# Optimization experiments

Hardware: AMD Instinct MI355X
Metric: run time of the kernel (lower is better)

The kernel has to match this reference:

```python
import math
import jax, jax.numpy as jnp
from jax import lax
import numpy as np

D_MODEL = 1024
BATCH = 16
SEQ = 2048
DEPTH = 1
DEC_BATCH = 128
DEC_SEQ = 8
PAST_LEN = 8192
PAGE_SIZE = 128

N_MEM = 256
GLA_HEADS = 4
GLA_DV = D_MODEL // (2 * GLA_HEADS)
GLA_DK = GLA_DV // 2
GLA_GATE_RANK = 16
GLA_TAU = 16.0
GLA_CHUNK = 64
MLA_HEADS = 8
MLA_V = D_MODEL // (2 * MLA_HEADS)
MLA_NOPE = MLA_V
MLA_ROPE = MLA_V // 2
MLA_Q_RANK = 3 * D_MODEL // 8
MLA_KV_RANK = D_MODEL // 4
ROPE_THETA = 10000.0
Q_BLOCK = 128
X_HEADS = 4
X_DIM = D_MODEL // 8
D_FF = 4 * D_MODEL
EPS = 1e-6

GLA_WIDTH = GLA_HEADS * GLA_DV
MLA_WIDTH = MLA_HEADS * MLA_V
MIX_WIDTH = GLA_WIDTH + MLA_WIDTH
IN_SIZES = (GLA_HEADS * GLA_DK, GLA_HEADS * GLA_DK, GLA_WIDTH, GLA_WIDTH, GLA_GATE_RANK,
            MLA_Q_RANK, MLA_KV_RANK, MLA_ROPE)
SPLIT_POINTS = tuple(int(v) for v in np.cumsum(IN_SIZES)[:-1])
D_IN = sum(IN_SIZES)
MLA_SCALE = (MLA_NOPE + MLA_ROPE) ** -0.5


def rms_norm(x, g):
    xf = x.astype(jnp.float32)
    y = xf * lax.rsqrt(jnp.mean(xf * xf, axis=-1, keepdims=True) + EPS)
    return (y * g.astype(jnp.float32)).astype(x.dtype)


def rope(x, pos):
    half = x.shape[-1] // 2
    inv = ROPE_THETA ** (-jnp.arange(half, dtype=jnp.float32) / half)
    ang = pos.astype(jnp.float32)[:, None] * inv[None, :]
    cos = jnp.cos(ang)[None, :, None, :]
    sin = jnp.sin(ang)[None, :, None, :]
    xf = x.astype(jnp.float32)
    x1, x2 = xf[..., :half], xf[..., half:]
    return jnp.concatenate([x1 * cos - x2 * sin, x2 * cos + x1 * sin], axis=-1).astype(x.dtype)


def gla_recurrence(q, k, v, log_a, s0):
    B, T = q.shape[:2]
    c = math.gcd(T, GLA_CHUNK)
    n = T // c

    def to_chunks(t):
        return jnp.moveaxis(t.reshape(B, n, c, *t.shape[2:]), 1, 0).astype(jnp.float32)

    qc, kc, vc, ac = to_chunks(q), to_chunks(k), to_chunks(v), to_chunks(log_a)
    causal = jnp.tril(jnp.ones((c, c), dtype=bool))[None, :, :, None, None]

    def step(s, inp):
        qi, ki, vi, ai = inp
        b = jnp.cumsum(ai, axis=1)
        o_inter = jnp.einsum('bthk,bhkv->bthv', qi * jnp.exp(b), s)
        diff = jnp.where(causal, b[:, :, None] - b[:, None, :], -jnp.inf)
        att = jnp.einsum('bthk,bshk,btshk->bhts', qi, ki, jnp.exp(diff))
        o_intra = jnp.einsum('bhts,bshv->bthv', att, vi)
        b_last = b[:, -1]
        s_new = s * jnp.exp(b_last)[..., None] + jnp.einsum(
            'bshk,bshv->bhkv', ki * jnp.exp(b_last[:, None] - b), vi)
        return s_new, o_inter + o_intra

    s_fin, o = lax.scan(step, s0.astype(jnp.float32), (qc, kc, vc, ac))
    o = jnp.moveaxis(o, 0, 1).reshape(B, T, GLA_HEADS, GLA_DV)
    return o, s_fin


def mix_inputs(h, pos, lp):
    B, T, _ = h.shape
    z = h @ lp['w_in']
    q, k, v, r, a, qa, kva, kpe = jnp.split(z, SPLIT_POINTS, axis=-1)
    q = q.reshape(B, T, GLA_HEADS, GLA_DK) * (GLA_DK ** -0.5)
    k = k.reshape(B, T, GLA_HEADS, GLA_DK)
    v = v.reshape(B, T, GLA_HEADS, GLA_DV)
    gate_pre = (a @ lp['w_gla_a2'] + lp['b_gla_a']).astype(jnp.float32)
    log_a = (jax.nn.log_sigmoid(gate_pre) / GLA_TAU).reshape(B, T, GLA_HEADS, GLA_DK)
    qf = (rms_norm(qa, lp['g_mla_qa']) @ lp['w_mla_qb']).reshape(B, T, MLA_HEADS, MLA_NOPE + MLA_ROPE)
    qn = rms_norm(qf[..., :MLA_NOPE], lp['g_q_nope'])
    qp = rope(rms_norm(qf[..., MLA_NOPE:], lp['g_q_rope']), pos)
    ckv = rms_norm(kva, lp['g_mla_kva'])
    kp = rope(rms_norm(kpe, lp['g_k_rope'])[:, :, None, :], pos)[:, :, 0]
    return (q, k, v, r, log_a), (qn, qp, ckv, kp)


def mla_decompress(ckv, lp):
    B, S, _ = ckv.shape
    kv = (ckv @ lp['w_mla_kvb']).reshape(B, S, MLA_HEADS, MLA_NOPE + MLA_V)
    kn = rms_norm(kv[..., :MLA_NOPE], lp['g_k_nope'])
    return kn, kv[..., MLA_NOPE:]


def mla_scores(qn, qp, kn, kp):
    s = jnp.einsum('bthd,bshd->bhts', qn, kn) + jnp.einsum('bthd,bsd->bhts', qp, kp)
    return s.astype(jnp.float32) * MLA_SCALE


def mla_prompt_attention(qn, qp, kn, kp, v):
    B, T = qn.shape[:2]
    qb = math.gcd(T, Q_BLOCK)
    nb = T // qb
    qn_b = qn.reshape(B, nb, qb, MLA_HEADS, MLA_NOPE).swapaxes(0, 1)
    qp_b = qp.reshape(B, nb, qb, MLA_HEADS, MLA_ROPE).swapaxes(0, 1)
    kpos = jnp.arange(T)

    def block(args):
        i, qn_i, qp_i = args
        s = mla_scores(qn_i, qp_i, kn, kp)
        qpos = i * qb + jnp.arange(qb)
        s = jnp.where(kpos[None, :] <= qpos[:, None], s, -jnp.inf)
        p = jax.nn.softmax(s, axis=-1).astype(v.dtype)
        return jnp.einsum('bhts,bshd->bthd', p, v)

    o = lax.map(block, (jnp.arange(nb), qn_b, qp_b))
    return o.swapaxes(0, 1).reshape(B, T, MLA_HEADS, MLA_V)


def online_update(carry, s, v):
    m, l, acc = carry
    m_new = jnp.maximum(m, jnp.max(s, axis=-1))
    corr = jnp.exp(m - m_new)
    p = jnp.exp(s - m_new[..., None])
    l = l * corr + jnp.sum(p, axis=-1)
    acc = acc * corr[..., None] + jnp.einsum('bhts,bshd->bhtd', p, v.astype(jnp.float32))
    return (m_new, l, acc)


def mla_sample_attention(qn, qp, ckv_new, kp_new, pool_ckv, pool_kpe, page_table, lp):
    B, T = qn.shape[:2]
    carry = (jnp.full((B, MLA_HEADS, T), -jnp.inf, jnp.float32),
             jnp.zeros((B, MLA_HEADS, T), jnp.float32),
             jnp.zeros((B, MLA_HEADS, T, MLA_V), jnp.float32))

    def page_step(c, pages):
        ckv = pool_ckv[pages]
        kp = pool_kpe[pages]
        kn, v = mla_decompress(ckv, lp)
        return online_update(c, mla_scores(qn, qp, kn, kp), v), None

    carry, _ = lax.scan(page_step, carry, page_table.T)
    kn, v = mla_decompress(ckv_new, lp)
    s = mla_scores(qn, qp, kn, kp_new)
    s = jnp.where(jnp.tril(jnp.ones((T, T), dtype=bool)), s, -jnp.inf)
    m, l, acc = online_update(carry, s, v)
    o = acc / l[..., None]
    return o.transpose(0, 2, 1, 3).astype(qn.dtype)


def mix_output(o_gla, r, o_mla, lp):
    B, T = r.shape[:2]
    og = rms_norm(o_gla.astype(r.dtype), lp['g_gla_o']).reshape(B, T, GLA_WIDTH) * jax.nn.silu(r)
    om = o_mla.reshape(B, T, MLA_WIDTH)
    return jnp.concatenate([og, om], axis=-1) @ lp['w_out']


def memory_kv(mem, lp):
    B, N, _ = mem.shape
    m = rms_norm(mem, lp['g_mem'])
    k = rms_norm((m @ lp['w_xk']).reshape(B, N, X_HEADS, X_DIM), lp['g_xk'])
    v = (m @ lp['w_xv']).reshape(B, N, X_HEADS, X_DIM)
    return k, v


def cross_attend(h, mk, mv, lp):
    B, T, _ = h.shape
    q = rms_norm((h @ lp['w_xq']).reshape(B, T, X_HEADS, X_DIM), lp['g_xq'])
    s = jnp.einsum('bthd,bnhd->bhtn', q, mk).astype(jnp.float32) * (X_DIM ** -0.5)
    p = jax.nn.softmax(s, axis=-1).astype(mv.dtype)
    o = jnp.einsum('bhtn,bnhd->bthd', p, mv).reshape(B, T, X_HEADS * X_DIM)
    return o @ lp['w_xo']


def ffn(h, lp):
    u = jnp.maximum(h @ lp['w_ff1'], 0)
    return (u * u) @ lp['w_ff2']


def prompt_layer(x, mem, lp):
    B, T, _ = x.shape
    pos = jnp.arange(T)
    h = rms_norm(x, lp['g_mix'])
    (q, k, v, r, log_a), (qn, qp, ckv, kp) = mix_inputs(h, pos, lp)
    s0 = jnp.zeros((B, GLA_HEADS, GLA_DK, GLA_DV), jnp.float32)
    o_gla, s_gla = gla_recurrence(q, k, v, log_a, s0)
    kn, vm = mla_decompress(ckv, lp)
    o_mla = mla_prompt_attention(qn, qp, kn, kp, vm)
    x = x + mix_output(o_gla, r, o_mla, lp)
    mk, mv = memory_kv(mem, lp)
    x = x + cross_attend(rms_norm(x, lp['g_x']), mk, mv, lp)
    x = x + ffn(rms_norm(x, lp['g_ff']), lp)
    return x, ckv, kp, mk, mv, s_gla.astype(x.dtype)


def sample_layer(x, pool_ckv, pool_kpe, page_table, mk, mv, s_prev, lp):
    B, T, _ = x.shape
    pos = PAST_LEN + jnp.arange(T)
    h = rms_norm(x, lp['g_mix'])
    (q, k, v, r, log_a), (qn, qp, ckv, kp) = mix_inputs(h, pos, lp)
    o_gla, s_gla = gla_recurrence(q, k, v, log_a, s_prev)
    o_mla = mla_sample_attention(qn, qp, ckv, kp, pool_ckv, pool_kpe, page_table, lp)
    x = x + mix_output(o_gla, r, o_mla, lp)
    x = x + cross_attend(rms_norm(x, lp['g_x']), mk, mv, lp)
    x = x + ffn(rms_norm(x, lp['g_ff']), lp)
    return x, ckv, kp, s_gla.astype(x.dtype)


def setup_inputs(seed: int = 0) -> dict:
    key = jax.random.key(seed)
    ks = iter(jax.random.split(key, 48))

    def nrm(shape, scale=1.0):
        return jax.random.normal(next(ks), shape, jnp.float32) * scale

    def gain(n):
        return 1.0 + nrm((DEPTH, n), 0.02)

    def lin(fi, fo):
        return nrm((DEPTH, fi, fo), fi ** -0.5)

    n_pages = PAST_LEN // PAGE_SIZE
    n_used = DEC_BATCH * n_pages
    n_pool = n_used + n_used // 4
    x_prompt = nrm((BATCH, SEQ, D_MODEL))
    x_sample = nrm((DEC_BATCH, DEC_SEQ, D_MODEL))
    mem_prompt = nrm((BATCH, N_MEM, D_MODEL))
    cache_ckv = nrm((DEPTH, n_pool, PAGE_SIZE, MLA_KV_RANK))
    cache_kpe = nrm((DEPTH, n_pool, PAGE_SIZE, MLA_ROPE))
    cache_mem_k = nrm((DEPTH, DEC_BATCH, N_MEM, X_HEADS, X_DIM))
    cache_mem_v = nrm((DEPTH, DEC_BATCH, N_MEM, X_HEADS, X_DIM))
    state_gla = nrm((DEPTH, DEC_BATCH, GLA_HEADS, GLA_DK, GLA_DV), 0.5)
    page_table = jax.random.permutation(next(ks), n_pool)[:n_used].reshape(DEC_BATCH, n_pages).astype(jnp.int32)
    return {
        'x_prompt': x_prompt, 'x_sample': x_sample, 'mem_prompt': mem_prompt,
        'cache_ckv': cache_ckv, 'cache_kpe': cache_kpe,
        'cache_mem_k': cache_mem_k, 'cache_mem_v': cache_mem_v,
        'state_gla': state_gla, 'page_table': page_table,
        'g_mix': gain(D_MODEL), 'w_in': lin(D_MODEL, D_IN),
        'w_gla_a2': lin(GLA_GATE_RANK, GLA_HEADS * GLA_DK), 'b_gla_a': nrm((DEPTH, GLA_HEADS * GLA_DK), 0.01),
# ... rest of the reference not shown
```

## Files before the change

kernel.hip:

```cpp
#ifdef EMU
#include "emu.h"
#define LDS
#else
#include <hip/hip_runtime.h>
#define LDS __attribute__((address_space(3)))
#define LAUNCH(kern, grid, block, smem, stream, ...) kern<<<grid, block, smem, stream>>>(__VA_ARGS__)
#endif
#include <cstdio>
#include <cstdint>
#include <cmath>
#define DI __device__ __forceinline__

#ifndef CFG_BATCH
#define CFG_BATCH 16
#define CFG_SEQ 2048
#define CFG_DECB 128
#define CFG_PAST 8192
#endif
#ifndef DUPP
#define DUPP 0
#endif
#ifndef DUPM
#define DUPM 0
#endif
// ... 5 lines not shown
typedef short bf16x8 __attribute__((ext_vector_type(8)));
typedef short s16x4 __attribute__((ext_vector_type(4)));
typedef float f32x4 __attribute__((ext_vector_type(4)));
typedef float f32x16 __attribute__((ext_vector_type(16)));
typedef unsigned u32x4 __attribute__((ext_vector_type(4)));
typedef unsigned u32x2 __attribute__((ext_vector_type(2)));

constexpr int DM = 1024, BATCH = CFG_BATCH, SEQ = CFG_SEQ, DECB = CFG_DECB, DECS = 8, PAST = CFG_PAST, PAGE = 128, NPAGES = PAST / PAGE;
constexpr int NMEM = 256, TP = BATCH * SEQ, TS = DECB * DECS, T = TP + TS, MROWS = BATCH * NMEM;
constexpr int DIN = 2224, DINP = 2304, DFF = 4096;
constexpr int ZQ = 0, ZK = 256, ZV = 512, ZR = 1024, ZA = 1536, ZQA = 1552, ZKVA = 1936, ZKPE = 2192;
constexpr float EPS = 1e-6f, MLA_SCALE = 0.10206207261596577f  , X_SCALE = 0.08838834764831845f  ;
constexpr int NC = SEQ / 64;
constexpr int NGP = BATCH * 4 * NC, NGS = DECB * 4, NGU = NGP + NGS;
constexpr int NSPLIT = NPAGES >= 8 ? 8 : NPAGES, PPS = NPAGES / NSPLIT;
constexpr int NU_SA = DECB * NSPLIT, NQB = SEQ / 256, NU_PA = BATCH * 8 * NQB;
constexpr int NU_XP = BATCH * 4 * NQB, NU_XS = DECB * 4;
static_assert(T % 256 == 0 && MROWS % 256 == 0 && SEQ % 256 == 0 && NPAGES % NSPLIT == 0, "shape assumptions");
constexpr int NTHREADS = 512, LDS_BYTES = 147456, LDS_CTL = LDS_BYTES - 256;

DI int tid_opaque() {
    int t = threadIdx.x;
#ifndef EMU
    asm volatile("" : "+v"(t));
#endif
    return t;
}
DI float bf2f(bf16 b) { return __uint_as_float(((unsigned)b) << 16); }
DI bf16 f2bf(float x) {
#ifdef EMU
    unsigned u = __float_as_uint(x); u += 0x7fffu + ((u >> 16) & 1u); return (bf16)(u >> 16);
#else
    return __builtin_bit_cast(unsigned short, (__bf16)x);
#endif
}
DI unsigned pk2(float a, float b) { return (unsigned)f2bf(a) | ((unsigned)f2bf(b) << 16); }
DI f32x16 zero16() { f32x16 z; for (int i = 0; i < 16; ++i) z[i] = 0.f; return z; }
DI f32x16 mfma32(bf16x8 a, bf16x8 b, f32x16 c) { return __builtin_amdgcn_mfma_f32_32x32x16_bf16(a, b, c, 0, 0, 0); }
DI int crow(int i, int h) { return (i & 3) + 8 * (i >> 2) + 4 * h; }
DI bf16x8 ld8(const LDS bf16* p) { return *(const LDS bf16x8*)p; }
DI bf16x8 ld8g(const bf16* p) { return *(const bf16x8*)p; }
DI bf16x8 ldperm(const LDS bf16* p16, int h) {
    const s16x4 lo = *(const LDS s16x4*)(p16 + 4 * h), hi = *(const LDS s16x4*)(p16 + 8 + 4 * h);
    return __builtin_shufflevector(lo, hi, 0, 1, 2, 3, 4, 5, 6, 7);
}
DI bf16x8 ldpermg(const bf16* p16, int h) {
    const s16x4 lo = *(const s16x4*)(p16 + 4 * h), hi = *(const s16x4*)(p16 + 8 + 4 * h);
    return __builtin_shufflevector(lo, hi, 0, 1, 2, 3, 4, 5, 6, 7);
}
DI bf16x8 pack8(float a0, float a1, float a2, float a3, float a4, float a5, float a6, float a7) {
    u32x4 p; p[0] = pk2(a0, a1); p[1] = pk2(a2, a3); p[2] = pk2(a4, a5); p[3] = pk2(a6, a7); return __builtin_bit_cast(bf16x8, p);
}
#define PACK(x, s) pack8((x)[8 * (s)], (x)[8 * (s) + 1], (x)[8 * (s) + 2], (x)[8 * (s) + 3], (x)[8 * (s) + 4], (x)[8 * (s) + 5], (x)[8 * (s) + 6], (x)[8 * (s) + 7])
DI float wsum(float v) { for (int o = 32; o >= 1; o >>= 1) v += __shfl_xor(v, o); return v; }
DI bf16x8 zero8() { bf16x8 z; for (int i = 0; i < 8; ++i) z[i] = 0; return z; }

DI unsigned imgb(unsigned row, unsigned ch) { return 256u * row + 16u * (ch ^ (((row & 3u) << 2) | ((row >> 2) & 3u))); }
DI bf16x8 img_row(const LDS unsigned char* img, unsigned row, unsigned s, unsigned hh) { return *(const LDS bf16x8*)(img + imgb(row, 2 * s + hh)); }
DI s16x4 tr16(const LDS unsigned char* a) {
#ifdef EMU
    return emu_tr16_b64(a);
#else
    return __builtin_amdgcn_ds_read_tr16_b64_v4i16((LDS s16x4*)a);
#endif
}
template <bool PERM> DI bf16x8 img_tr(const LDS unsigned char* img, unsigned lane, unsigned c, unsigned k16) {
// ... 304 lines not shown
                for (int q = 0; q < 4; ++q) { const float c = v[q] * rs * p.g_kva[lane + 64 * q]; oc[lane + 64 * q] = c; p.CKVB[(size_t)t * 256 + lane + 64 * q] = f2bf(c); } }
            { const float v = lane < 32 ? bf2f(z[ZKPE + lane]) : 0.f; const float ss = wsum(v * v); const float rs = rsqrtf(ss * (1.0f / 32.0f) + EPS);
                const float xn = v * rs * p.g_kr[lane & 31]; const float o = rope32(xn, lane, row_pos(t));
                if (lane < 32) { float* ok = t < TP ? p.o_kpep + (size_t)t * 32 : p.o_kpes + (size_t)(t - TP) * 32; ok[lane] = o; p.KPB[(size_t)t * 32 + lane] = f2bf(o); } }
        } else {
            const int r = row - T; const float* s = p.MKV + (size_t)r * 1024;
            float v[8]; float ss = 0.f;
#pragma unroll
            for (int q = 0; q < 8; ++q) { v[q] = s[lane * 8 + q]; ss += v[q] * v[q]; }
            ss += __shfl_xor(ss, 1); ss += __shfl_xor(ss, 2); ss += __shfl_xor(ss, 4); ss += __shfl_xor(ss, 8);
            const float rs = rsqrtf(ss * (1.0f / 128.0f) + EPS);
#pragma unroll
            for (int q = 0; q < 8; ++q) { const int c = lane * 8 + q; const float k = v[q] * rs * p.g_xk[c & 127]; p.o_mkp[(size_t)r * 512 + c] = k; p.MKB[(size_t)r * 512 + c] = f2bf(k);
                const float vv = s[512 + c]; p.o_mvp[(size_t)r * 512 + c] = vv; p.MVB[(size_t)r * 512 + c] = f2bf(vv); }
        }
    }
}

DI void phase_post_qkv(const Params& p) {
    const int tid = tid_opaque(), wid = __builtin_amdgcn_readfirstlane(tid >> 6), lane = tid & 63;
    for (int t = TP + blockIdx.x * 8 + wid; t < T; t += gridDim.x * 8) {
        const bf16* qf = p.QF + (size_t)t * 768; const int pos = row_pos(t);
        for (int h = 0; h < 8; ++h) {
            const float v = bf2f(qf[h * 96 + lane]); const float ss = wsum(v * v); const float rs = rsqrtf(ss * (1.0f / 64.0f) + EPS);
            p.QN[((size_t)t * 8 + h) * 96 + lane] = f2bf(v * rs * p.g_qn[lane] * MLA_SCALE);
            const float vr = lane < 32 ? bf2f(qf[h * 96 + 64 + lane]) : 0.f; const float ssr = wsum(vr * vr); const float rsr = rsqrtf(ssr * (1.0f / 32.0f) + EPS);
            const float xr = vr * rsr * p.g_qr[lane & 31]; const float o = rope32(xr, lane, pos);
            if (lane < 32) p.QN[((size_t)t * 8 + h) * 96 + 64 + lane] = f2bf(o * MLA_SCALE);
        }
    }
}
struct GlaUnit { int t0, h, nv; };
DI GlaUnit gla_unit(int u) { GlaUnit g; if (u < NGP) { const int b = u / (4 * NC), h = (u / NC) % 4, c = u % NC; g.t0 = b * SEQ + c * 64; g.h = h; g.nv = 64; } else { const int us = u - NGP; g.t0 = TP + (us >> 2) * DECS; g.h = us & 3; g.nv = DECS; } return g; }
DI void gla_cumsum(const Params& p, const GlaUnit& g, LDS float* LA, int tid) {
    for (int i = tid; i < 64 * 64; i += NTHREADS) { const int s = i >> 6, kd = i & 63; LA[s * 65 + kd] = s < g.nv ? p.LOGA[(size_t)(g.t0 + s) * 256 + g.h * 64 + kd] : 0.f; }
    __syncthreads();
    if (tid < 64) { float a = 0.f; for (int s = 0; s < 64; ++s) { a += LA[s * 65 + tid]; LA[s * 65 + tid] = a; } }
    __syncthreads();
}
constexpr int GL_LA = 0, GL_KH = 16640  , GL_VT = GL_KH + 64 * 72 * 2, GL_QT = GL_VT + 128 * 72 * 2, GL_ST = GL_QT + 64 * 72 * 2, GL_ATT = GL_ST + 128 * 72 * 2, GL_OB = GL_ATT + 64 * 72 * 2, GL_END = GL_OB + 64 * 129 * 4;
static_assert(GL_END <= LDS_CTL && GL_KH % 16 == 0 && GL_OB % 16 == 0, "GLA LDS map");
DI void phase_gla_a(const Params& p, LDS unsigned char* lds) {
    const int tid = tid_opaque(), wid = __builtin_amdgcn_readfirstlane(tid >> 6), lane = tid & 63, r = lane & 31, hh = lane >> 5;
    LDS float* LA = (LDS float*)(lds + GL_LA); LDS bf16* KH = (LDS bf16*)(lds + GL_KH); LDS bf16* VT = (LDS bf16*)(lds + GL_VT);
    for (int u = blockIdx.x; u < NGU; u += gridDim.x) {
        const GlaUnit g = gla_unit(u);
        gla_cumsum(p, g, LA, tid);
        for (int i = tid; i < 64 * 64; i += NTHREADS) { const int s = i >> 6, kd = i & 63;
            float v = 0.f; if (s < g.nv) v = bf2f(p.Z[(size_t)(g.t0 + s) * DINP + ZK + g.h * 64 + kd]) * expf(LA[63 * 65 + kd] - LA[s * 65 + kd]);
            KH[kd * 72 + s] = f2bf(v); }
        for (int i = tid; i < 64 * 128; i += NTHREADS) { const int s = i >> 7, dv = i & 127;
            VT[dv * 72 + s] = s < g.nv ? p.Z[(size_t)(g.t0 + s) * DINP + ZV + g.h * 128 + dv] : (bf16)0; }
        if (tid < 64) p.DDEC[(size_t)u * 64 + tid] = expf(LA[63 * 65 + tid]);
        __syncthreads();
        { const int mt = wid & 1, nt = wid >> 1; f32x16 acc = zero16();
#pragma unroll
            for (int ks = 0; ks < 4; ++ks) acc = mfma32(ld8(KH + (32 * mt + r) * 72 + 16 * ks + 8 * hh), ld8(VT + (32 * nt + r) * 72 + 16 * ks + 8 * hh), acc);
            float* d = p.DS + (size_t)u * 8192;
#pragma unroll
            for (int i = 0; i < 16; ++i) d[(32 * mt + crow(i, hh)) * 128 + 32 * nt + r] = acc[i]; }
        __syncthreads();
    }
}
DI void phase_gla_b(const Params& p) {
    const int gid = blockIdx.x * NTHREADS + tid_opaque(), gsz = gridDim.x * NTHREADS;
    for (int e = gid; e < BATCH * 4 * 8192; e += gsz) { const int bh = e >> 13, idx = e & 8191, kd = idx >> 7; float S = 0.f;
        for (int c = 0; c < NC; ++c) { const size_t u = (size_t)bh * NC + c; const float d = p.DS[u * 8192 + idx]; p.DS[u * 8192 + idx] = S; S = S * p.DDEC[u * 64 + kd] + d; }
        p.o_glap[e] = S; }
    for (int e = gid; e < DECB * 4 * 8192; e += gsz) { const int bh = e >> 13, idx = e & 8191, kd = idx >> 7; const size_t u = (size_t)NGP + bh;
        p.o_glas[e] = p.sgla[e] * p.DDEC[u * 64 + kd] + p.DS[u * 8192 + idx]; }
}
DI void gla_c_unit(const Params& p, LDS unsigned char* lds, int u) {
    const int tid = tid_opaque(), wid = __builtin_amdgcn_readfirstlane(tid >> 6), lane = tid & 63, r = lane & 31, hh = lane >> 5;
    LDS float* LA = (LDS float*)(lds + GL_LA); LDS bf16* KT = (LDS bf16*)(lds + GL_KH); LDS bf16* VT = (LDS bf16*)(lds + GL_VT); LDS bf16* QT = (LDS bf16*)(lds + GL_QT);
    LDS bf16* ST = (LDS bf16*)(lds + GL_ST); LDS bf16* ATT = (LDS bf16*)(lds + GL_ATT); LDS float* OB = (LDS float*)(lds + GL_OB);
    const GlaUnit g = gla_unit(u);
    gla_cumsum(p, g, LA, tid);
    for (int i = tid; i < 64 * 64; i += NTHREADS) { const int s = i >> 6, kd = i & 63; float q = 0.f, k = 0.f;
        if (s < g.nv) { const bf16* z = p.Z + (size_t)(g.t0 + s) * DINP; const float b = LA[s * 65 + kd]; q = bf2f(z[ZQ + g.h * 64 + kd]) * expf(b) * 0.125f; k = bf2f(z[ZK + g.h * 64 + kd]) * expf(-b); }
        QT[s * 72 + kd] = f2bf(q); KT[s * 72 + kd] = f2bf(k); }
    for (int i = tid; i < 64 * 128; i += NTHREADS) { const int s = i >> 7, dv = i & 127;
        VT[dv * 72 + s] = s < g.nv ? p.Z[(size_t)(g.t0 + s) * DINP + ZV + g.h * 128 + dv] : (bf16)0; }
    { const float* sp = u < NGP ? p.DS + (size_t)u * 8192 : p.sgla + (size_t)(u - NGP) * 8192;
        for (int i = tid; i < 8192; i += NTHREADS) { const int kd = i >> 7, dv = i & 127; ST[dv * 72 + kd] = f2bf(sp[i]); } }
    __syncthreads();
    if (wid < 4) { const int mt = wid & 1, nt = wid >> 1; f32x16 acc = zero16();
#pragma unroll
        for (int ks = 0; ks < 4; ++ks) acc = mfma32(ld8(QT + (32 * mt + r) * 72 + 16 * ks + 8 * hh), ld8(KT + (32 * nt + r) * 72 + 16 * ks + 8 * hh), acc);
#pragma unroll
        for (int i = 0; i < 16; ++i) { const int t = 32 * mt + crow(i, hh), s = 32 * nt + r; ATT[t * 72 + s] = f2bf(s <= t ? acc[i] : 0.f); } }
    __syncthreads();
    { const int mt = wid & 1, nt = wid >> 1; f32x16 acc = zero16();
#pragma unroll
        for (int ks = 0; ks < 4; ++ks) acc = mfma32(ld8(QT + (32 * mt + r) * 72 + 16 * ks + 8 * hh), ld8(ST + (32 * nt + r) * 72 + 16 * ks + 8 * hh), acc);
#pragma unroll
        for (int ks = 0; ks < 4; ++ks) acc = mfma32(ld8(ATT + (32 * mt + r) * 72 + 16 * ks + 8 * hh), ld8(VT + (32 * nt + r) * 72 + 16 * ks + 8 * hh), acc);
#pragma unroll
        for (int i = 0; i < 16; ++i) OB[(32 * mt + crow(i, hh)) * 129 + 32 * nt + r] = acc[i]; }
    __syncthreads();
    for (int t = wid; t < g.nv; t += 8) { const float o0 = OB[t * 129 + lane], o1 = OB[t * 129 + 64 + lane]; const float ss = wsum(o0 * o0 + o1 * o1); const float rs = rsqrtf(ss * (1.0f / 128.0f) + EPS);
        const bf16* z = p.Z + (size_t)(g.t0 + t) * DINP + ZR + g.h * 128; bf16* o = p.OMIX + (size_t)(g.t0 + t) * DM + g.h * 128;
        const float r0 = bf2f(z[lane]), r1 = bf2f(z[64 + lane]);
        o[lane] = f2bf(o0 * rs * p.g_gla_o[lane] * (r0 / (1.0f + expf(-r0)))); o[64 + lane] = f2bf(o1 * rs * p.g_gla_o[64 + lane] * (r1 / (1.0f + expf(-r1)))); }
}
constexpr int PA_IMG = 0, PA_KP = 2 * 32768, PA_END = PA_KP + 2 * 128 * 40 * 2;
static_assert(PA_END <= LDS_CTL, "prompt attention LDS map");
DI void pattn_stage_load(const Params& p, size_t kr0, int h, int tid, bf16x8 (&kv)[4], bf16x8& kp) {
#pragma unroll
    for (int j = 0; j < 4; ++j) { const int c = tid + NTHREADS * j, key = c >> 4, ch = c & 15; kv[j] = ld8g(p.KV + (kr0 + key) * 1024 + h * 128 + ch * 8); }
    kp = ld8g(p.KPB + (kr0 + (tid >> 2)) * 32 + (tid & 3) * 8);
}
DI void pattn_stage_store(const Params& p, LDS unsigned char* img, LDS bf16* kpl, int tid, const bf16x8 (&kv)[4], const bf16x8& kp) {
    const int ch = tid & 15;
    f32x4 g0 = {1.f, 1.f, 1.f, 1.f}, g1 = g0; if (ch < 8) { g0 = *(const f32x4*)(p.g_kn + ch * 8); g1 = *(const f32x4*)(p.g_kn + ch * 8 + 4); }
#pragma unroll
    for (int j = 0; j < 4; ++j) { const int key = (tid + NTHREADS * j) >> 4; float f[8]; float ss = 0.f;
#pragma unroll
        for (int q = 0; q < 8; ++q) { f[q] = bf2f((bf16)kv[j][q]); ss += f[q] * f[q]; }
        ss += __shfl_xor(ss, 1); ss += __shfl_xor(ss, 2); ss += __shfl_xor(ss, 4);
        const float rs = ch < 8 ? rsqrtf(ss * (1.0f / 64.0f) + EPS) : 1.0f;
        *(LDS bf16x8*)(img + imgb(key, ch)) = pack8(f[0] * rs * g0[0], f[1] * rs * g0[1], f[2] * rs * g0[2], f[3] * rs * g0[3], f[4] * rs * g1[0], f[5] * rs * g1[1], f[6] * rs * g1[2], f[7] * rs * g1[3]); }
    *(LDS bf16x8*)(kpl + (tid >> 2) * 40 + (tid & 3) * 8) = kp;
}
DI void pattn_unit(const Params& p, LDS unsigned char* lds, int u) {
    const int tid = tid_opaque(), wid = __builtin_amdgcn_readfirstlane(tid >> 6), lane = tid & 63, r = lane & 31, hh = lane >> 5;
    const int qb = NQB - 1 - u / (BATCH * 8), bh = u % (BATCH * 8), b = bh >> 3, h = bh & 7;
    const int qw0 = qb * 256 + 32 * wid, qpos = qw0 + r; const size_t trow = (size_t)b * SEQ + qpos;
    bf16x8 kvr[4], kpr;
    pattn_stage_load(p, (size_t)b * SEQ, h, tid, kvr, kpr);
    bf16x8 qf[6];
    { float ss = 0.f, sr = 0.f; float f[6][8];
#pragma unroll
        for (int ks = 0; ks < 6; ++ks) { const bf16x8 raw = ld8g(p.QF + trow * 768 + h * 96 + 16 * ks + 8 * hh);
#pragma unroll
            for (int j = 0; j < 8; ++j) { f[ks][j] = bf2f((bf16)raw[j]); if (ks < 4) ss += f[ks][j] * f[ks][j]; else sr += f[ks][j] * f[ks][j]; } }
        ss += __shfl_xor(ss, 32); sr += __shfl_xor(sr, 32);
        const float rs = rsqrtf(ss * (1.0f / 64.0f) + EPS) * MLA_SCALE, rr = rsqrtf(sr * (1.0f / 32.0f) + EPS) * MLA_SCALE;
#pragma unroll
        for (int ks = 0; ks < 4; ++ks) { const f32x4 g0 = *(const f32x4*)(p.g_qn + 16 * ks + 8 * hh), g1 = *(const f32x4*)(p.g_qn + 16 * ks + 8 * hh + 4);
            qf[ks] = pack8(f[ks][0] * rs * g0[0], f[ks][1] * rs * g0[1], f[ks][2] * rs * g0[2], f[ks][3] * rs * g0[3], f[ks][4] * rs * g1[0], f[ks][5] * rs * g1[1], f[ks][6] * rs * g1[2], f[ks][7] * rs * g1[3]); }
        float o1[8], o2[8];
#pragma unroll
        for (int j = 0; j < 8; ++j) { const int i = 8 * hh + j; const float x1 = f[4][j] * rr * p.g_qr[i], x2 = f[5][j] * rr * p.g_qr[16 + i];
            const float ang = (float)qpos * expf(-(float)i * (9.210340371976184f / 16.0f)); const float c = cosf(ang), s = sinf(ang);
            o1[j] = x1 * c - x2 * s; o2[j] = x2 * c + x1 * s; }
        qf[4] = pack8(o1[0], o1[1], o1[2], o1[3], o1[4], o1[5], o1[6], o1[7]); qf[5] = pack8(o2[0], o2[1], o2[2], o2[3], o2[4], o2[5], o2[6], o2[7]); }
    f32x16 o0 = zero16(), o1 = zero16(); float m = -INFINITY, l = 0.f;
    const int nkt = 2 * (qb + 1);
    pattn_stage_store(p, lds + PA_IMG, (LDS bf16*)(lds + PA_KP), tid, kvr, kpr);
    __syncthreads();
    for (int kt = 0; kt < nkt; ++kt) {
        const int k0 = kt * 128; LDS unsigned char* img = lds + PA_IMG + (kt & 1) * 32768; const LDS bf16* kpl = (const LDS bf16*)(lds + PA_KP) + (kt & 1) * 128 * 40;
        if (kt + 1 < nkt) pattn_stage_load(p, (size_t)b * SEQ + k0 + 128, h, tid, kvr, kpr);
#pragma unroll 1
        for (int half = 0; half < 2; ++half) { const int kb = 64 * half;
            if (k0 + kb <= qw0 + 31) {
                f32x16 s0 = zero16(), s1 = zero16();
#pragma unroll
                for (int ks = 0; ks < 4; ++ks) { s0 = mfma32(img_row(img, kb + r, ks, hh), qf[ks], s0); s1 = mfma32(img_row(img, kb + 32 + r, ks, hh), qf[ks], s1); }
#pragma unroll
                for (int ks = 0; ks < 2; ++ks) { s0 = mfma32(ld8(kpl + (kb + r) * 40 + 16 * ks + 8 * hh), qf[4 + ks], s0); s1 = mfma32(ld8(kpl + (kb + 32 + r) * 40 + 16 * ks + 8 * hh), qf[4 + ks], s1); }
                float tmax = -INFINITY;
                if (k0 + kb + 63 > qw0) {
#pragma unroll
                    for (int i = 0; i < 16; ++i) { const int key = k0 + kb + crow(i, hh); if (key > qpos) s0[i] = -INFINITY; if (key + 32 > qpos) s1[i] = -INFINITY; } }
#pragma unroll
                for (int i = 0; i < 16; ++i) tmax = fmaxf(tmax, fmaxf(s0[i], s1[i]));
                tmax = fmaxf(tmax, __shfl_xor(tmax, 32));
                const float mn = fmaxf(m, tmax), corr = expf(m - mn); m = mn; float ps = 0.f;
#pragma unroll
                for (int i = 0; i < 16; ++i) { s0[i] = expf(s0[i] - mn); s1[i] = expf(s1[i] - mn); ps += s0[i] + s1[i]; }
                l = l * corr + ps;
#pragma unroll
                for (int i = 0; i < 16; ++i) { o0[i] *= corr; o1[i] *= corr; }
#pragma unroll
                for (int s = 0; s < 2; ++s) { const bf16x8 pa = PACK(s0, s), pb = PACK(s1, s);
                    o0 = mfma32(img_tr<true>(img, lane, 2, kb + 16 * s), pa, o0); o1 = mfma32(img_tr<true>(img, lane, 3, kb + 16 * s), pa, o1);
                    o0 = mfma32(img_tr<true>(img, lane, 2, kb + 32 + 16 * s), pb, o0); o1 = mfma32(img_tr<true>(img, lane, 3, kb + 32 + 16 * s), pb, o1); }
            }
        }
        if (kt + 1 < nkt) pattn_stage_store(p, lds + PA_IMG + ((kt + 1) & 1) * 32768, (LDS bf16*)(lds + PA_KP) + ((kt + 1) & 1) * 128 * 40, tid, kvr, kpr);
        __syncthreads();
    }
    l += __shfl_xor(l, 32); const float il = 1.0f / l;
    bf16* o = p.OMIX + trow * DM + 512 + h * 64;
#pragma unroll
    for (int g = 0; g < 4; ++g) { u32x2 w0, w1; w0[0] = pk2(o0[4 * g] * il, o0[4 * g + 1] * il); w0[1] = pk2(o0[4 * g + 2] * il, o0[4 * g + 3] * il); w1[0] = pk2(o1[4 * g] * il, o1[4 * g + 1] * il); w1[1] = pk2(o1[4 * g + 2] * il, o1[4 * g + 3] * il);
        *(u32x2*)(o + 8 * g + 4 * hh) = w0; *(u32x2*)(o + 32 + 8 * g + 4 * hh) = w1; }
}

constexpr int XA_K = 0, XA_V = 256 * 136 * 2, XA_END = XA_V + 128 * 264 * 2;
static_assert(XA_END <= LDS_CTL && XA_V % 16 == 0, "cross-attention LDS map");
DI void xattn_unit(const Params& p, LDS unsigned char* lds, int u) {
    const int tid = tid_opaque(), wid = __builtin_amdgcn_readfirstlane(tid >> 6), lane = tid & 63, r = lane & 31, hh = lane >> 5;
    LDS bf16* KX = (LDS bf16*)(lds + XA_K); LDS bf16* VX = (LDS bf16*)(lds + XA_V);
    int b, h, nrows; size_t tbase;
    if (u < NU_XP) { b = u / (4 * NQB); h = (u / NQB) & 3; const int qc = u % NQB; nrows = 256; tbase = (size_t)b * SEQ + qc * 256;
        for (int i = tid; i < 256 * 16; i += NTHREADS) { const int key = i >> 4, c8 = (i & 15) * 8; const size_t src = ((size_t)b * 256 + key) * 512 + h * 128 + c8;
            *(LDS bf16x8*)(KX + key * 136 + c8) = ld8g(p.MKB + src); const bf16x8 v = ld8g(p.MVB + src);
#pragma unroll
            for (int j = 0; j < 8; ++j) VX[(c8 + j) * 264 + key] = (bf16)v[j]; }
    } else { const int us = u - NU_XP; b = us >> 2; h = us & 3; nrows = DECS; tbase = (size_t)TP + b * DECS;
        for (int i = tid; i < 256 * 32; i += NTHREADS) { const int key = i >> 5, c4 = (i & 31) * 4; const size_t src = (((size_t)b * 256 + key) * 4 + h) * 128 + c4;
            const f32x4 k = *(const f32x4*)(p.cmk + src), v = *(const f32x4*)(p.cmv + src); u32x2 w; w[0] = pk2(k[0], k[1]); w[1] = pk2(k[2], k[3]); *(LDS u32x2*)(KX + key * 136 + c4) = w;
#pragma unroll
            for (int j = 0; j < 4; ++j) VX[(c4 + j) * 264 + key] = f2bf(v[j]); }
    }
    __syncthreads();
    if (32 * wid < nrows) {
        const bool valid = 32 * wid + r < nrows; const size_t trow = tbase + 32 * wid + (valid ? r : 0);
        bf16x8 qf[8]; float ss = 0.f;
#pragma unroll
        for (int ks = 0; ks < 8; ++ks) { qf[ks] = ld8g(p.XQ + trow * 512 + h * 128 + 16 * ks + 8 * hh);
#pragma unroll
            for (int j = 0; j < 8; ++j) { const float v = bf2f((bf16)qf[ks][j]); ss += v * v; } }
        ss += __shfl_xor(ss, 32); const float rs = valid ? rsqrtf(ss * (1.0f / 128.0f) + EPS) * X_SCALE : 0.f;
#pragma unroll
        for (int ks = 0; ks < 8; ++ks) { float q[8];
#pragma unroll
            for (int j = 0; j < 8; ++j) q[j] = bf2f((bf16)qf[ks][j]) * rs * p.g_xq[16 * ks + 8 * hh + j];
            qf[ks] = pack8(q[0], q[1], q[2], q[3], q[4], q[5], q[6], q[7]); }
        f32x16 o[4];
#pragma unroll
        for (int d = 0; d < 4; ++d) o[d] = zero16();
        float m = -INFINITY, l = 0.f;
        for (int kt = 0; kt < 4; ++kt) {
            f32x16 s0 = zero16(), s1 = zero16();
#pragma unroll
            for (int ks = 0; ks < 8; ++ks) { s0 = mfma32(ld8(KX + (64 * kt + r) * 136 + 16 * ks + 8 * hh), qf[ks], s0); s1 = mfma32(ld8(KX + (64 * kt + 32 + r) * 136 + 16 * ks + 8 * hh), qf[ks], s1); }
            float tmax = -INFINITY;
#pragma unroll
            for (int i = 0; i < 16; ++i) tmax = fmaxf(tmax, fmaxf(s0[i], s1[i]));
            tmax = fmaxf(tmax, __shfl_xor(tmax, 32));
            const float mn = fmaxf(m, tmax), corr = expf(m - mn); m = mn; float ps = 0.f;
#pragma unroll
            for (int i = 0; i < 16; ++i) { s0[i] = expf(s0[i] - mn); s1[i] = expf(s1[i] - mn); ps += s0[i] + s1[i]; }
            l = l * corr + ps;
#pragma unroll
            for (int d = 0; d < 4; ++d)
#pragma unroll
                for (int i = 0; i < 16; ++i) o[d][i] *= corr;
#pragma unroll
            for (int s = 0; s < 2; ++s) { const bf16x8 pa = PACK(s0, s), pb = PACK(s1, s);
#pragma unroll
                for (int d = 0; d < 4; ++d) { o[d] = mfma32(ldperm(VX + (32 * d + r) * 264 + 64 * kt + 16 * s, hh), pa, o[d]); o[d] = mfma32(ldperm(VX + (32 * d + r) * 264 + 64 * kt + 32 + 16 * s, hh), pb, o[d]); } }
        }
        l += __shfl_xor(l, 32); const float il = 1.0f / l;
        if (valid) { bf16* op = p.XO + trow * 512 + h * 128;
#pragma unroll
            for (int d = 0; d < 4; ++d)
#pragma unroll
                for (int g = 0; g < 4; ++g) { u32x2 w; w[0] = pk2(o[d][4 * g] * il, o[d][4 * g + 1] * il); w[1] = pk2(o[d][4 * g + 2] * il, o[d][4 * g + 3] * il); *(u32x2*)(op + 32 * d + 8 * g + 4 * hh) = w; } }
    }
}
constexpr int SA_F32 = 0, SA_KPF = 65536, SA_CK = SA_KPF + 8192, SA_KP = SA_CK + 32768, SA_P = SA_KP + 64 * 40 * 2, SA_QS = SA_P + 64 * 72 * 2, SA_CORR = SA_QS + 65 * 104 * 2, SA_END = SA_CORR + 1024;
static_assert(SA_END <= LDS_CTL && SA_KP % 16 == 0 && SA_P % 16 == 0 && SA_QS % 16 == 0 && SA_CORR % 16 == 0, "sample attention LDS map");
DI void sattn_issue(const Params& p, LDS unsigned char* lds, int pid, int half, int wid, int lane) {
    const size_t key0 = (size_t)pid * PAGE + half * 64;
#pragma unroll
    for (int i = 0; i < 8; ++i) { const int key = wid * 8 + i; dma16(p.cckv + (key0 + key) * 256 + lane * 4, lds + SA_F32 + key * 1024); }
    dma16(p.ckpe + (key0 + wid * 8 + (lane >> 3)) * 32 + (lane & 7) * 4, lds + SA_KPF + wid * 1024);
}
DI void sattn_convert(LDS unsigned char* lds) {
    const int tid = tid_opaque();
#pragma unroll
    for (int j = 0; j < 4; ++j) { const int i = tid + NTHREADS * j, key = i >> 5, c32 = i & 31;
        const f32x4 a = *(const LDS f32x4*)(lds + SA_F32 + key * 1024 + c32 * 32), bq = *(const LDS f32x4*)(lds + SA_F32 + key * 1024 + c32 * 32 + 16);
        u32x4 w; w[0] = pk2(a[0], a[1]); w[1] = pk2(a[2], a[3]); w[2] = pk2(bq[0], bq[1]); w[3] = pk2(bq[2], bq[3]);
        *(LDS u32x4*)(lds + SA_CK + (c32 >> 4) * 16384 + imgb(key, c32 & 15)) = w; }
// ... 30 lines not shown
    for (int tile = 0; tile < ntile; ++tile) {
        const bool newt = tile == npt;
        unsigned lo_ = lane;
#ifndef EMU
        asm volatile("" : "+v"(lo_));
#endif
        const unsigned l15o = lo_ & 15, quado = lo_ >> 4;
        if (tile + 1 < npt) sattn_issue(p, lds, rdlane(pidv, (tile + 1) >> 1), (tile + 1) & 1, wid, lane);
#pragma unroll 1
        for (int kg = 0; kg < 4; ++kg) {
            f32x4 x[4];
#pragma unroll
            for (int dt = 0; dt < 4; ++dt) x[dt] = (f32x4){0.f, 0.f, 0.f, 0.f};
#pragma unroll
            for (int ks = 0; ks < 8; ++ks) { const bf16x8 cb = *(const LDS bf16x8*)(CK + (ks >> 2) * 16384 + imgb(16 * kg + l15o, 4 * (ks & 3) + quado));
#pragma unroll
                for (int dt = 0; dt < 4; ++dt) x[dt] = __builtin_amdgcn_mfma_f32_16x16x32_bf16(wk[dt][ks], cb, x[dt], 0, 0, 0); }
            float ss = 0.f;
#pragma unroll
            for (int dt = 0; dt < 4; ++dt) ss += x[dt][0] * x[dt][0] + x[dt][1] * x[dt][1] + x[dt][2] * x[dt][2] + x[dt][3] * x[dt][3];
            ss += __shfl_xor(ss, 16); ss += __shfl_xor(ss, 32); const float inv = rsqrtf(ss * (1.0f / 64.0f) + EPS);
            f32x4 z = {0.f, 0.f, 0.f, 0.f};
#pragma unroll
            for (int pp = 0; pp < 2; ++pp) {
                const bf16x8 a = pack8(x[2 * pp][0] * inv, x[2 * pp][1] * inv, x[2 * pp][2] * inv, x[2 * pp][3] * inv, x[2 * pp + 1][0] * inv, x[2 * pp + 1][1] * inv, x[2 * pp + 1][2] * inv, x[2 * pp + 1][3] * inv);
                const s16x4 q0 = *(const LDS s16x4*)(QS + qrow * 104 + 32 * pp + 4 * quad), q1 = *(const LDS s16x4*)(QS + qrow * 104 + 32 * pp + 16 + 4 * quad);
                z = __builtin_amdgcn_mfma_f32_16x16x32_bf16(a, __builtin_shufflevector(q0, q1, 0, 1, 2, 3, 4, 5, 6, 7), z, 0, 0, 0); }
            z = __builtin_amdgcn_mfma_f32_16x16x32_bf16(ld8(KP + (16 * kg + l15) * 40 + 8 * quad), ld8(QS + qrow * 104 + 64 + 8 * quad), z, 0, 0, 0);
            float tmax = -INFINITY;
#pragma unroll
            for (int j = 0; j < 4; ++j) { const int key = 16 * kg + 4 * quad + j; if (newt && (key > l15 || key >= DECS)) z[j] = -INFINITY; tmax = fmaxf(tmax, z[j]); }
            tmax = fmaxf(tmax, __shfl_xor(tmax, 16)); tmax = fmaxf(tmax, __shfl_xor(tmax, 32));
            if (l15 >= 8 || (newt && kg > 0)) tmax = fmaxf(tmax, -1e30f);
            const float mn = fmaxf(m, tmax), corr = expf(m - mn); m = mn;
#pragma unroll
            for (int j = 0; j < 4; ++j) z[j] = expf(z[j] - mn);
            l = l * corr + (z[0] + z[1]) + (z[2] + z[3]);
            if (l15 < 8) { u32x2 w; w[0] = pk2(z[0], z[1]); w[1] = pk2(z[2], z[3]); *(LDS u32x2*)(PA + (h * 8 + l15) * 72 + 16 * kg + 4 * quad) = w;
                if (quad == 0) CORR[kg * 64 + h * 8 + l15] = corr; }
        }
        bar_lds();
#pragma unroll
        for (int ks = 0; ks < 4; ++ks) { const float c0 = CORR[ks * 64 + r], c1 = CORR[ks * 64 + 32 + r];
#pragma unroll
            for (int i = 0; i < 16; ++i) { acc0[i] *= c0; acc1[i] *= c1; }
            const bf16x8 a = img_tr<false>(CK + (wid >> 2) * 16384, lo_, wid & 3, 16 * ks);
            acc0 = mfma32(a, ld8(PA + r * 72 + 16 * ks + 8 * hh), acc0); acc1 = mfma32(a, ld8(PA + (32 + r) * 72 + 16 * ks + 8 * hh), acc1); }
        if (tile + 1 < ntile) {
            if (tile + 1 < npt) { wait_vm0(); bar_lds(); sattn_convert(lds); }
            else { bar_lds(); const size_t t0 = (size_t)TP + b * DECS;
                for (int i = tid; i < 64 * 32; i += NTHREADS) { const int key = i >> 5, c32 = i & 31; bf16x8 v = zero8(); if (key < DECS) v = ld8g(p.CKVB + (t0 + key) * 256 + c32 * 8);
                    *(LDS bf16x8*)(CK + (c32 >> 4) * 16384 + imgb(key, c32 & 15)) = v; }
                for (int i = tid; i < 64 * 32; i += NTHREADS) { const int key = i >> 5, c = i & 31; KP[key * 40 + c] = key < DECS ? p.KPB[(t0 + key) * 32 + c] : (bf16)0; } }
            bar_lds();
        }
    }
    { const int t2 = tid_opaque(), w2 = __builtin_amdgcn_readfirstlane(t2 >> 6), l2 = t2 & 63, r2 = l2 & 31, h2 = l2 >> 5;
        float* pa = p.PACC + (size_t)u * 64 * 256;
#pragma unroll
        for (int g = 0; g < 4; ++g) { f32x4 v0 = {acc0[4 * g], acc0[4 * g + 1], acc0[4 * g + 2], acc0[4 * g + 3]}, v1 = {acc1[4 * g], acc1[4 * g + 1], acc1[4 * g + 2], acc1[4 * g + 3]};
            *(f32x4*)(pa + (size_t)r2 * 256 + 32 * w2 + 8 * g + 4 * h2) = v0; *(f32x4*)(pa + (size_t)(32 + r2) * 256 + 32 * w2 + 8 * g + 4 * h2) = v1; }
        l += __shfl_xor(l, 16); l += __shfl_xor(l, 32);
        if (l2 < 8) { p.PML[((size_t)u * 64 + w2 * 8 + r2) * 2] = m; p.PML[((size_t)u * 64 + w2 * 8 + r2) * 2 + 1] = l; } }
}
DI void phase_sattn_combine(const Params& p, LDS unsigned char* lds) {
    const int tid = tid_opaque();
    LDS float* AC = (LDS float*)lds; LDS float* WS = (LDS float*)(lds + 8 * 256 * 4);
    for (int u = blockIdx.x; u < DECB * 8; u += gridDim.x) { const int b = u >> 3, h = u & 7;
        if (tid < 8) { const int hq = h * 8 + tid; float M = -INFINITY; for (int j = 0; j < NSPLIT; ++j) M = fmaxf(M, p.PML[((size_t)(b * NSPLIT + j) * 64 + hq) * 2]);
// ... 231 lines not shown
```

Measured before the change: 3.164 ms.

## Restructure GLA chunk phases with parallel scan, swizzled LDS images, and fast exp2

Replaces the serial 64-step per-column cumsum of log-gates with a two-level parallel scan across all 512 threads. GLA chunk staging moves to swizzled LDS images loaded with vectorized accesses, and the intra-chunk attention is computed in registers and fed straight into the output MFMA, so the ATT and OB LDS round-trips go away. The output RMSNorm and swish gate are fused into the MFMA epilogue through a small per-row sum-of-squares buffer. All softmax and gate exponentials switch to a hardware exp2-based fexp, which trades a little accuracy for fewer instructions.

```diff
diff --git a/kernel.hip b/kernel.hip
--- a/kernel.hip
+++ b/kernel.hip
@@ -61,6 +61,13 @@
     unsigned u = __float_as_uint(x); u += 0x7fffu + ((u >> 16) & 1u); return (bf16)(u >> 16);
 #else
     return __builtin_bit_cast(unsigned short, (__bf16)x);
+#endif
+}
+DI float fexp(float x) {
+#ifdef EMU
+    return exp2f(x * 1.4426950408889634f);
+#else
+    return __builtin_amdgcn_exp2f(x * 1.4426950408889634f);
 #endif
 }
 DI unsigned pk2(float a, float b) { return (unsigned)f2bf(a) | ((unsigned)f2bf(b) << 16); }
@@ -431,30 +438,40 @@
 }
 struct GlaUnit { int t0, h, nv; };
 DI GlaUnit gla_unit(int u) { GlaUnit g; if (u < NGP) { const int b = u / (4 * NC), h = (u / NC) % 4, c = u % NC; g.t0 = b * SEQ + c * 64; g.h = h; g.nv = 64; } else { const int us = u - NGP; g.t0 = TP + (us >> 2) * DECS; g.h = us & 3; g.nv = DECS; } return g; }
-DI void gla_cumsum(const Params& p, const GlaUnit& g, LDS float* LA, int tid) {
-    for (int i = tid; i < 64 * 64; i += NTHREADS) { const int s = i >> 6, kd = i & 63; LA[s * 65 + kd] = s < g.nv ? p.LOGA[(size_t)(g.t0 + s) * 256 + g.h * 64 + kd] : 0.f; }
+constexpr int GL_QK = 0, GL_V = 16384, GL_S = 32768, GL_TOT = 49152, GL_SS = GL_TOT + 2048, GL_END = GL_SS + 1024;
+static_assert(GL_END <= LDS_CTL, "GLA LDS map");
+DI float gla_scan(const Params& p, const GlaUnit& g, LDS unsigned char* lds, int c, int sb, float (&b)[8]) {
+    LDS float* TOT = (LDS float*)(lds + GL_TOT); float a = 0.f;
+#pragma unroll
+    for (int i = 0; i < 8; ++i) { const int s = 8 * sb + i; a += s < g.nv ? p.LOGA[(size_t)(g.t0 + s) * 256 + g.h * 64 + c] : 0.f; b[i] = a; }
+    TOT[sb * 64 + c] = a;
     __syncthreads();
-    if (tid < 64) { float a = 0.f; for (int s = 0; s < 64; ++s) { a += LA[s * 65 + tid]; LA[s * 65 + tid] = a; } }
-    __syncthreads();
-}
-constexpr int GL_LA = 0, GL_KH = 16640  , GL_VT = GL_KH + 64 * 72 * 2, GL_QT = GL_VT + 128 * 72 * 2, GL_ST = GL_QT + 64 * 72 * 2, GL_ATT = GL_ST + 128 * 72 * 2, GL_OB = GL_ATT + 64 * 72 * 2, GL_END = GL_OB + 64 * 129 * 4;
-static_assert(GL_END <= LDS_CTL && GL_KH % 16 == 0 && GL_OB % 16 == 0, "GLA LDS map");
+    float pre = 0.f, tot = 0.f;
+#pragma unroll
+    for (int q = 0; q < 8; ++q) { const float v = TOT[q * 64 + c]; tot += v; if (q < sb) pre += v; }
+#pragma unroll
+    for (int i = 0; i < 8; ++i) b[i] += pre;
+    return tot;
+}
+DI void gla_put(LDS unsigned char* img, int row, int col, float v) { *(LDS bf16*)(img + imgb(row, col >> 3) + 2 * (col & 7)) = f2bf(v); }
+DI void gla_stage_v(const Params& p, const GlaUnit& g, LDS unsigned char* lds, int tid) {
+#pragma unroll
+    for (int j = 0; j < 2; ++j) { const int cidx = tid + NTHREADS * j, s = cidx >> 4, ch = cidx & 15; bf16x8 v = zero8(); if (s < g.nv) v = ld8g(p.Z + (size_t)(g.t0 + s) * DINP + ZV + g.h * 128 + ch * 8);
+        *(LDS bf16x8*)(lds + GL_V + imgb(s, ch)) = v; }
+}
 DI void phase_gla_a(const Params& p, LDS unsigned char* lds) {
     const int tid = tid_opaque(), wid = __builtin_amdgcn_readfirstlane(tid >> 6), lane = tid & 63, r = lane & 31, hh = lane >> 5;
-    LDS float* LA = (LDS float*)(lds + GL_LA); LDS bf16* KH = (LDS bf16*)(lds + GL_KH); LDS bf16* VT = (LDS bf16*)(lds + GL_VT);
     for (int u = blockIdx.x; u < NGU; u += gridDim.x) {
-        const GlaUnit g = gla_unit(u);
-        gla_cumsum(p, g, LA, tid);
-        for (int i = tid; i < 64 * 64; i += NTHREADS) { const int s = i >> 6, kd = i & 63;
-            float v = 0.f; if (s < g.nv) v = bf2f(p.Z[(size_t)(g.t0 + s) * DINP + ZK + g.h * 64 + kd]) * expf(LA[63 * 65 + kd] - LA[s * 65 + kd]);
-            KH[kd * 72 + s] = f2bf(v); }
-        for (int i = tid; i < 64 * 128; i += NTHREADS) { const int s = i >> 7, dv = i & 127;
-            VT[dv * 72 + s] = s < g.nv ? p.Z[(size_t)(g.t0 + s) * DINP + ZV + g.h * 128 + dv] : (bf16)0; }
-        if (tid < 64) p.DDEC[(size_t)u * 64 + tid] = expf(LA[63 * 65 + tid]);
+        const GlaUnit g = gla_unit(u); const int c = tid & 63, sb = tid >> 6;
+        float b[8]; const float bl = gla_scan(p, g, lds, c, sb, b);
+#pragma unroll
+        for (int i = 0; i < 8; ++i) { const int s = 8 * sb + i; float v = 0.f; if (s < g.nv) v = bf2f(p.Z[(size_t)(g.t0 + s) * DINP + ZK + g.h * 64 + c]) * fexp(bl - b[i]); gla_put(lds + GL_QK, s, c, v); }
+        gla_stage_v(p, g, lds, tid);
+        if (tid < 64) p.DDEC[(size_t)u * 64 + tid] = fexp(bl);
         __syncthreads();
         { const int mt = wid & 1, nt = wid >> 1; f32x16 acc = zero16();
 #pragma unroll
-            for (int ks = 0; ks < 4; ++ks) acc = mfma32(ld8(KH + (32 * mt + r) * 72 + 16 * ks + 8 * hh), ld8(VT + (32 * nt + r) * 72 + 16 * ks + 8 * hh), acc);
+            for (int ks = 0; ks < 4; ++ks) acc = mfma32(img_tr<false>(lds + GL_QK, lane, mt, 16 * ks), img_tr<false>(lds + GL_V, lane, nt, 16 * ks), acc);
             float* d = p.DS + (size_t)u * 8192;
 #pragma unroll
             for (int i = 0; i < 16; ++i) d[(32 * mt + crow(i, hh)) * 128 + 32 * nt + r] = acc[i]; }
@@ -471,36 +488,46 @@
 }
 DI void gla_c_unit(const Params& p, LDS unsigned char* lds, int u) {
     const int tid = tid_opaque(), wid = __builtin_amdgcn_readfirstlane(tid >> 6), lane = tid & 63, r = lane & 31, hh = lane >> 5;
-    LDS float* LA = (LDS float*)(lds + GL_LA); LDS bf16* KT = (LDS bf16*)(lds + GL_KH); LDS bf16* VT = (LDS bf16*)(lds + GL_VT); LDS bf16* QT = (LDS bf16*)(lds + GL_QT);
-    LDS bf16* ST = (LDS bf16*)(lds + GL_ST); LDS bf16* ATT = (LDS bf16*)(lds + GL_ATT); LDS float* OB = (LDS float*)(lds + GL_OB);
-    const GlaUnit g = gla_unit(u);
-    gla_cumsum(p, g, LA, tid);
-    for (int i = tid; i < 64 * 64; i += NTHREADS) { const int s = i >> 6, kd = i & 63; float q = 0.f, k = 0.f;
-        if (s < g.nv) { const bf16* z = p.Z + (size_t)(g.t0 + s) * DINP; const float b = LA[s * 65 + kd]; q = bf2f(z[ZQ + g.h * 64 + kd]) * expf(b) * 0.125f; k = bf2f(z[ZK + g.h * 64 + kd]) * expf(-b); }
-        QT[s * 72 + kd] = f2bf(q); KT[s * 72 + kd] = f2bf(k); }
-    for (int i = tid; i < 64 * 128; i += NTHREADS) { const int s = i >> 7, dv = i & 127;
-        VT[dv * 72 + s] = s < g.nv ? p.Z[(size_t)(g.t0 + s) * DINP + ZV + g.h * 128 + dv] : (bf16)0; }
+    const GlaUnit g = gla_unit(u); const int c = tid & 63, sb = tid >> 6;
+    { float b[8]; gla_scan(p, g, lds, c, sb, b);
+#pragma unroll
+        for (int i = 0; i < 8; ++i) { const int s = 8 * sb + i; float q = 0.f, k = 0.f;
+            if (s < g.nv) { const bf16* z = p.Z + (size_t)(g.t0 + s) * DINP; q = bf2f(z[ZQ + g.h * 64 + c]) * fexp(b[i]) * 0.125f; k = bf2f(z[ZK + g.h * 64 + c]) * fexp(-b[i]); }
+            gla_put(lds + GL_QK, s, c, q); gla_put(lds + GL_QK, s, 64 + c, k); } }
+    gla_stage_v(p, g, lds, tid);
     { const float* sp = u < NGP ? p.DS + (size_t)u * 8192 : p.sgla + (size_t)(u - NGP) * 8192;
-        for (int i = tid; i < 8192; i += NTHREADS) { const int kd = i >> 7, dv = i & 127; ST[dv * 72 + kd] = f2bf(sp[i]); } }
+#pragma unroll
+        for (int j = 0; j < 2; ++j) { const int cidx = tid + NTHREADS * j, kd = cidx >> 4, ch = cidx & 15; const f32x4 a = *(const f32x4*)(sp + kd * 128 + ch * 8), bq = *(const f32x4*)(sp + kd * 128 + ch * 8 + 4);
+            *(LDS bf16x8*)(lds + GL_S + imgb(kd, ch)) = pack8(a[0], a[1], a[2], a[3], bq[0], bq[1], bq[2], bq[3]); } }
     __syncthreads();
-    if (wid < 4) { const int mt = wid & 1, nt = wid >> 1; f32x16 acc = zero16();
-#pragma unroll
-        for (int ks = 0; ks < 4; ++ks) acc = mfma32(ld8(QT + (32 * mt + r) * 72 + 16 * ks + 8 * hh), ld8(KT + (32 * nt + r) * 72 + 16 * ks + 8 * hh), acc);
-#pragma unroll
-        for (int i = 0; i < 16; ++i) { const int t = 32 * mt + crow(i, hh), s = 32 * nt + r; ATT[t * 72 + s] = f2bf(s <= t ? acc[i] : 0.f); } }
+    const int dvt = wid & 3, tt = wid >> 2;
+    f32x16 o = zero16();
+#pragma unroll
+    for (int ks = 0; ks < 4; ++ks) o = mfma32(img_tr<false>(lds + GL_S, lane, dvt, 16 * ks), img_row(lds + GL_QK, 32 * tt + r, ks, hh), o);
+#pragma unroll
+    for (int st = 0; st < 2; ++st) if (st <= tt) {
+        f32x16 x = zero16();
+#pragma unroll
+        for (int ks = 0; ks < 4; ++ks) x = mfma32(img_row(lds + GL_QK, 32 * st + r, 4 + ks, hh), img_row(lds + GL_QK, 32 * tt + r, ks, hh), x);
+        if (st == tt) {
+#pragma unroll
+            for (int i = 0; i < 16; ++i) if (crow(i, hh) > r) x[i] = 0.f; }
+#pragma unroll
+        for (int s2 = 0; s2 < 2; ++s2) o = mfma32(img_tr<true>(lds + GL_V, lane, dvt, 32 * st + 16 * s2), PACK(x, s2), o);
+    }
+    LDS float* SS = (LDS float*)(lds + GL_SS); float ss = 0.f;
+#pragma unroll
+    for (int i = 0; i < 16; ++i) ss += o[i] * o[i];
+    ss += __shfl_xor(ss, 32); if (hh == 0) SS[dvt * 64 + 32 * tt + r] = ss;
     __syncthreads();
-    { const int mt = wid & 1, nt = wid >> 1; f32x16 acc = zero16();
-#pragma unroll
-        for (int ks = 0; ks < 4; ++ks) acc = mfma32(ld8(QT + (32 * mt + r) * 72 + 16 * ks + 8 * hh), ld8(ST + (32 * nt + r) * 72 + 16 * ks + 8 * hh), acc);
-#pragma unroll
-        for (int ks = 0; ks < 4; ++ks) acc = mfma32(ld8(ATT + (32 * mt + r) * 72 + 16 * ks + 8 * hh), ld8(VT + (32 * nt + r) * 72 + 16 * ks + 8 * hh), acc);
-#pragma unroll
-        for (int i = 0; i < 16; ++i) OB[(32 * mt + crow(i, hh)) * 129 + 32 * nt + r] = acc[i]; }
-    __syncthreads();
-    for (int t = wid; t < g.nv; t += 8) { const float o0 = OB[t * 129 + lane], o1 = OB[t * 129 + 64 + lane]; const float ss = wsum(o0 * o0 + o1 * o1); const float rs = rsqrtf(ss * (1.0f / 128.0f) + EPS);
-        const bf16* z = p.Z + (size_t)(g.t0 + t) * DINP + ZR + g.h * 128; bf16* o = p.OMIX + (size_t)(g.t0 + t) * DM + g.h * 128;
-        const float r0 = bf2f(z[lane]), r1 = bf2f(z[64 + lane]);
-        o[lane] = f2bf(o0 * rs * p.g_gla_o[lane] * (r0 / (1.0f + expf(-r0)))); o[64 + lane] = f2bf(o1 * rs * p.g_gla_o[64 + lane] * (r1 / (1.0f + expf(-r1)))); }
+    const int t = 32 * tt + r;
+    if (t < g.nv) { const float rs = rsqrtf((SS[t] + SS[64 + t] + SS[128 + t] + SS[192 + t]) * (1.0f / 128.0f) + EPS);
+        const bf16* z = p.Z + (size_t)(g.t0 + t) * DINP + ZR + g.h * 128 + 32 * dvt + 4 * hh; bf16* op = p.OMIX + (size_t)(g.t0 + t) * DM + g.h * 128 + 32 * dvt + 4 * hh; const float* gg = p.g_gla_o + 32 * dvt + 4 * hh;
+#pragma unroll
+        for (int q = 0; q < 4; ++q) { const s16x4 rg = *(const s16x4*)(z + 8 * q); const f32x4 g4 = *(const f32x4*)(gg + 8 * q); float w[4];
+#pragma unroll
+            for (int j = 0; j < 4; ++j) { const float rr = bf2f((bf16)rg[j]); w[j] = o[4 * q + j] * rs * g4[j] * (rr / (1.0f + fexp(-rr))); }
+            u32x2 pk; pk[0] = pk2(w[0], w[1]); pk[1] = pk2(w[2], w[3]); *(u32x2*)(op + 8 * q) = pk; } }
 }
 constexpr int PA_IMG = 0, PA_KP = 2 * 32768, PA_END = PA_KP + 2 * 128 * 40 * 2;
 static_assert(PA_END <= LDS_CTL, "prompt attention LDS map");
@@ -566,9 +593,9 @@
 #pragma unroll
                 for (int i = 0; i < 16; ++i) tmax = fmaxf(tmax, fmaxf(s0[i], s1[i]));
                 tmax = fmaxf(tmax, __shfl_xor(tmax, 32));
-                const float mn = fmaxf(m, tmax), corr = expf(m - mn); m = mn; float ps = 0.f;
-#pragma unroll
-                for (int i = 0; i < 16; ++i) { s0[i] = expf(s0[i] - mn); s1[i] = expf(s1[i] - mn); ps += s0[i] + s1[i]; }
+                const float mn = fmaxf(m, tmax), corr = fexp(m - mn); m = mn; float ps = 0.f;
+#pragma unroll
+                for (int i = 0; i < 16; ++i) { s0[i] = fexp(s0[i] - mn); s1[i] = fexp(s1[i] - mn); ps += s0[i] + s1[i]; }
                 l = l * corr + ps;
 #pragma unroll
                 for (int i = 0; i < 16; ++i) { o0[i] *= corr; o1[i] *= corr; }
@@ -631,9 +658,9 @@
 #pragma unroll
             for (int i = 0; i < 16; ++i) tmax = fmaxf(tmax, fmaxf(s0[i], s1[i]));
             tmax = fmaxf(tmax, __shfl_xor(tmax, 32));
-            const float mn = fmaxf(m, tmax), corr = expf(m - mn); m = mn; float ps = 0.f;
-#pragma unroll
-            for (int i = 0; i < 16; ++i) { s0[i] = expf(s0[i] - mn); s1[i] = expf(s1[i] - mn); ps += s0[i] + s1[i]; }
+            const float mn = fmaxf(m, tmax), corr = fexp(m - mn); m = mn; float ps = 0.f;
+#pragma unroll
+            for (int i = 0; i < 16; ++i) { s0[i] = fexp(s0[i] - mn); s1[i] = fexp(s1[i] - mn); ps += s0[i] + s1[i]; }
             l = l * corr + ps;
 #pragma unroll
             for (int d = 0; d < 4; ++d)
@@ -730,9 +757,9 @@
             for (int j = 0; j < 4; ++j) { const int key = 16 * kg + 4 * quad + j; if (newt && (key > l15 || key >= DECS)) z[j] = -INFINITY; tmax = fmaxf(tmax, z[j]); }
             tmax = fmaxf(tmax, __shfl_xor(tmax, 16)); tmax = fmaxf(tmax, __shfl_xor(tmax, 32));
             if (l15 >= 8 || (newt && kg > 0)) tmax = fmaxf(tmax, -1e30f);
-            const float mn = fmaxf(m, tmax), corr = expf(m - mn); m = mn;
-#pragma unroll
-            for (int j = 0; j < 4; ++j) z[j] = expf(z[j] - mn);
+            const float mn = fmaxf(m, tmax), corr = fexp(m - mn); m = mn;
+#pragma unroll
+            for (int j = 0; j < 4; ++j) z[j] = fexp(z[j] - mn);
             l = l * corr + (z[0] + z[1]) + (z[2] + z[3]);
             if (l15 < 8) { u32x2 w; w[0] = pk2(z[0], z[1]); w[1] = pk2(z[2], z[3]); *(LDS u32x2*)(PA + (h * 8 + l15) * 72 + 16 * kg + 4 * quad) = w;
                 if (quad == 0) CORR[kg * 64 + h * 8 + l15] = corr; }
```

After: 2.798 ms. -11.6%, faster.
